# Performance work log

Measured on AMD Instinct MI355X. Metric: run time of the kernel, lower is better.

Reference implementation:

```python
"""Hybrid bidirectional encoder block (1 layer) with parallel gated token mixers and a PEER channel mixer.

Per layer l:
  h    = RMSNorm(x)
  proj = h @ W_in            single combined projection, columns partitioned into
                             [HGRN2 q | HGRN2 i | HGRN2 f_fwd | HGRN2 f_bwd | HGRN2 out-gate |
                              conv B | conv C | conv h | memory-attn q | 3 merge gates]
  A: bidirectional HGRN2 (4 heads, state 128x128, chunkwise), group RMSNorm, swish output gate
  B: short gated conv  y = B * conv3(C * h), centred depthwise width-3
  M: 4-head cross-attention into 256 memory tokens (mem)
  each branch projected to D_MODEL, merged with per-channel sigmoid gates, one output projection
  x    = x + W_out(sum_n sigmoid(g_n) * W_n(branch_n))
  x    = x + PEER(RMSNorm(x))   8 heads, product keys 128x128 -> 16384 single-neuron experts
  y    = RMSNorm_final(x)
Inputs: x (BATCH, SEQ, D_MODEL), mem (BATCH, 256, D_MODEL), per-layer weights.
Output: (BATCH, SEQ, D_MODEL).
"""
import jax, jax.numpy as jnp
from jax import lax

D_MODEL = 1024
BATCH = 16
SEQ = 2048
DEPTH = 1

EPS = 1e-6
N_MEM = 256
BRANCH_WIDTH = 512
N_BRANCH = 3
HG_HEADS = 4
HG_DK = 128
HG_DV = 128
HG_WIDTH = HG_HEADS * HG_DV
HG_CHUNK = 64
SC_WIDTH = BRANCH_WIDTH
SC_KERNEL = 3
MX_HEADS = 4
MX_HD = 128
MX_WIDTH = MX_HEADS * MX_HD
IN_SPLITS = tuple(BRANCH_WIDTH * i for i in range(1, 10))
IN_COLS = 9 * BRANCH_WIDTH + N_BRANCH * D_MODEL
PEER_HEADS = 8
PEER_NKEYS = 128
PEER_N = PEER_NKEYS * PEER_NKEYS
PEER_DQ = 256
PEER_TOPK = 16
PEER_TOKEN_BLOCK = 128


def rms_norm(x, g):
    xf = x.astype(jnp.float32)
    y = xf * lax.rsqrt(jnp.mean(xf * xf, axis=-1, keepdims=True) + EPS)
    return (y * g.astype(jnp.float32)).astype(x.dtype)


def hgrn2_chunk_scan(q, k, v, log_f):
    """Forward-direction HGRN2 recurrence in chunkwise form (float32).
    S_t = diag(f_t) S_{t-1} + k_t v_t^T,  o_t = S_t^T q_t.
    q, k, log_f: (B, S, H, DK); v: (B, S, H, DV) -> (B, S, H, DV)."""
    B, S, H, _ = q.shape
    C = HG_CHUNK
    n = S // C
    to_chunks = lambda t: t.reshape(B, n, C, H, t.shape[-1]).transpose(0, 3, 1, 2, 4)
    q, k, v, log_f = map(to_chunks, (q, k, v, log_f))
    G = jnp.cumsum(log_f, axis=3)
    G_ref = G[:, :, :, C // 2 - 1:C // 2, :]
    q_r = q * jnp.exp(G - G_ref)
    k_r = k * jnp.exp(G_ref - G)
    scores = jnp.einsum('bhncd,bhnsd->bhncs', q_r, k_r)
    mask = jnp.tril(jnp.ones((C, C), dtype=bool))
    intra = jnp.einsum('bhncs,bhnse->bhnce', jnp.where(mask, scores, 0.0), v)
    G_last = G[:, :, :, -1:, :]
    dS = jnp.einsum('bhncd,bhnce->bhnde', k * jnp.exp(G_last - G), v)
    decay = jnp.exp(G_last[:, :, :, 0, :])

    def step(S_prev, inp):
        dS_c, dec_c = inp
        return dec_c[..., None] * S_prev + dS_c, S_prev

    S0 = jnp.zeros((B, H, q.shape[-1], v.shape[-1]), jnp.float32)
    _, S_start = lax.scan(step, S0, (jnp.moveaxis(dS, 2, 0), jnp.moveaxis(decay, 2, 0)))
    S_start = jnp.moveaxis(S_start, 0, 2)
    inter = jnp.einsum('bhncd,bhnde->bhnce', q * jnp.exp(G), S_start)
    o = intra + inter
    return o.transpose(0, 2, 3, 1, 4).reshape(B, S, H, v.shape[-1])


def hgrn2_direction(q, v, z, lb, reverse):
    """One scan direction with its own forget-gate logits z and lower bound lb."""
    B, S = z.shape[:2]
    zf = z.astype(jnp.float32)
    log_f = jnp.log(lb + (1.0 - lb) * jax.nn.sigmoid(zf))
    k = (1.0 - lb) * jax.nn.sigmoid(-zf)
    heads = lambda t: t.reshape(B, S, HG_HEADS, HG_DK)
    args = (heads(q), heads(k), v.reshape(B, S, HG_HEADS, HG_DV), heads(log_f))
    if reverse:
        args = tuple(jnp.flip(t, axis=1) for t in args)
    o = hgrn2_chunk_scan(*args)
    return jnp.flip(o, axis=1) if reverse else o


def token_mixers(h, mem, w_in, lb, hg_norm_g, sc_conv_w, mem_norm_g, w_mem_kv, w_branch, w_out):
    B, S, _ = h.shape
    proj = h @ w_in
    hq, hi, hf_fwd, hf_bwd, hg, sb, sc, sh, mq, gates = jnp.split(proj, IN_SPLITS, axis=-1)

    q = jax.nn.silu(hq.astype(jnp.float32))
    v = hi.astype(jnp.float32)
    o = hgrn2_direction(q, v, hf_fwd, lb[0], False) + hgrn2_direction(q, v, hf_bwd, lb[1], True)
    o = o * lax.rsqrt(jnp.mean(o * o, axis=-1, keepdims=True) + EPS)
    y_hg = (o.reshape(B, S, HG_WIDTH) * hg_norm_g.astype(jnp.float32)
            * jax.nn.silu(hg.astype(jnp.float32))).astype(h.dtype)

    u = sc * sh
    conv = lax.conv_general_dilated(u, sc_conv_w[:, None, :], window_strides=(1,), padding='SAME',
                                    dimension_numbers=('NWC', 'WIO', 'NWC'),
                                    feature_group_count=SC_WIDTH)
    y_sc = sb * conv

    m = rms_norm(mem, mem_norm_g)
    mk, mv = jnp.split(m @ w_mem_kv, 2, axis=-1)
    qh = mq.reshape(B, S, MX_HEADS, MX_HD)
    kh = mk.reshape(B, N_MEM, MX_HEADS, MX_HD)
    vh = mv.reshape(B, N_MEM, MX_HEADS, MX_HD)
    logits = jnp.einsum('bshd,bmhd->bhsm', qh, kh).astype(jnp.float32) * (MX_HD ** -0.5)
    p = jax.nn.softmax(logits, axis=-1).astype(h.dtype)
    y_mx = jnp.einsum('bhsm,bmhd->bshd', p, vh).reshape(B, S, MX_WIDTH)

    branches = jnp.stack([y_hg, y_sc, y_mx], axis=2)
    projected = jnp.einsum('bsnc,ncd->bsnd', branches, w_branch)
    gate = jax.nn.sigmoid(gates.reshape(B, S, N_BRANCH, D_MODEL))
    merged = jnp.sum(gate * projected, axis=2)
    return merged @ w_out


def peer(h, w_q, sub_keys, u, v):
    """Product-key retrieval over PEER_N single-neuron experts."""
    B, S, D = h.shape
    T = B * S
    hf = h.reshape(T, D)
    q = (hf @ w_q).reshape(T, PEER_HEADS, 2, PEER_DQ // 2).astype(jnp.float32)
    s = jnp.einsum('thpd,hpkd->thpk', q, sub_keys.astype(jnp.float32))
    top_s, top_i = lax.top_k(s, PEER_TOPK)
    cand_s = (top_s[:, :, 0, :, None] + top_s[:, :, 1, None, :]).reshape(T, PEER_HEADS, -1)
    cand_i = (top_i[:, :, 0, :, None] * PEER_NKEYS + top_i[:, :, 1, None, :]).reshape(T, PEER_HEADS, -1)
    best_s, best_pos = lax.top_k(cand_s, PEER_TOPK)
    expert_idx = jnp.take_along_axis(cand_i, best_pos, axis=-1)
    gate = jax.nn.softmax(best_s, axis=-1).astype(h.dtype)

    nb = T // PEER_TOKEN_BLOCK

    def block(args):
        xb, idxb, gb = args
        ub = jnp.take(u, idxb, axis=0)
        act = jax.nn.gelu(jnp.einsum('td,thkd->thk', xb, ub), approximate=False)
        vb = jnp.take(v, idxb, axis=0)
        return jnp.einsum('thk,thkd->td', gb * act, vb)

    out = lax.map(block, (hf.reshape(nb, PEER_TOKEN_BLOCK, D),
                          expert_idx.reshape(nb, PEER_TOKEN_BLOCK, PEER_HEADS, PEER_TOPK),
                          gate.reshape(nb, PEER_TOKEN_BLOCK, PEER_HEADS, PEER_TOPK)))
    return out.reshape(B, S, D)


def setup_inputs(seed: int = 0) -> dict:
    key = jax.random.key(seed)
    ks = jax.random.split(key, 20)
    f32 = jnp.float32
    nrm = lambda k, shape, scale: jax.random.normal(k, shape, f32) * scale
    gain = lambda k, shape: 1.0 + 0.05 * jax.random.normal(k, shape, f32)
    return {
        "x": nrm(ks[0], (BATCH, SEQ, D_MODEL), 1.0),
        "mem": nrm(ks[1], (BATCH, N_MEM, D_MODEL), 1.0),
        "norm_mix_g": gain(ks[2], (DEPTH, D_MODEL)),
        "w_in": nrm(ks[3], (DEPTH, D_MODEL, IN_COLS), D_MODEL ** -0.5),
        "hg_lb": nrm(ks[4], (DEPTH + 1, 2, HG_WIDTH), 0.1),
        "hg_norm_g": gain(ks[5], (DEPTH, HG_WIDTH)),
        "sc_conv_w": nrm(ks[6], (DEPTH, SC_KERNEL, SC_WIDTH), SC_KERNEL ** -0.5),
        "mem_norm_g": gain(ks[7], (DEPTH, D_MODEL)),
        "w_mem_kv": nrm(ks[8], (DEPTH, D_MODEL, 2 * MX_WIDTH), D_MODEL ** -0.5),
        "w_branch": nrm(ks[9], (DEPTH, N_BRANCH, BRANCH_WIDTH, D_MODEL), BRANCH_WIDTH ** -0.5),
        "w_out": nrm(ks[10], (DEPTH, D_MODEL, D_MODEL), D_MODEL ** -0.5),
        "norm_ffn_g": gain(ks[11], (DEPTH, D_MODEL)),
        "peer_w_q": nrm(ks[12], (DEPTH, D_MODEL, PEER_HEADS * PEER_DQ), D_MODEL ** -0.5),
        "peer_sub_keys": nrm(ks[13], (DEPTH, PEER_HEADS, 2, PEER_NKEYS, PEER_DQ // 2), (PEER_DQ // 2) ** -0.5),
        "peer_u": nrm(ks[14], (DEPTH, PEER_N, D_MODEL), D_MODEL ** -0.5),
        "peer_v": nrm(ks[15], (DEPTH, PEER_N, D_MODEL), D_MODEL ** -0.5),
        "final_norm_g": gain(ks[16], (D_MODEL,)),
    }


def reference(x, mem, norm_mix_g, w_in, hg_lb, hg_norm_g, sc_conv_w, mem_norm_g, w_mem_kv,
              w_branch, w_out, norm_ffn_g, peer_w_q, peer_sub_keys, peer_u, peer_v, final_norm_g):
    lb_table = jnp.cumsum(jax.nn.softmax(hg_lb.astype(jnp.float32), axis=0), axis=0)
    for l in range(DEPTH):
        h = rms_norm(x, norm_mix_g[l])
        x = x + token_mixers(h, mem, w_in[l], lb_table[l], hg_norm_g[l], sc_conv_w[l],
                             mem_norm_g[l], w_mem_kv[l], w_branch[l], w_out[l])
        h = rms_norm(x, norm_ffn_g[l])
        x = x + peer(h, peer_w_q[l], peer_sub_keys[l], peer_u[l], peer_v[l])
    return rms_norm(x, final_norm_g)
```

## Files before the change

### kernel.hip

```cpp
#include <hip/hip_runtime.h>
#include <cstdio>
#include <cstdint>

#ifndef MK_N_LAUNCHES
#define MK_N_LAUNCHES 1
#endif

#define LAS __attribute__((address_space(3)))
#define GAS __attribute__((address_space(1)))
typedef unsigned short bf16;
typedef short bf16x8 __attribute__((ext_vector_type(8)));
typedef short s16x4 __attribute__((ext_vector_type(4)));
typedef short v4i16_t __attribute__((ext_vector_type(4)));
typedef float f32x2 __attribute__((ext_vector_type(2)));
typedef float f32x4 __attribute__((ext_vector_type(4)));
typedef float f32x16 __attribute__((ext_vector_type(16)));
typedef unsigned u32x2 __attribute__((ext_vector_type(2)));
typedef unsigned u32x4 __attribute__((ext_vector_type(4)));
typedef __bf16 bf16x2_t __attribute__((ext_vector_type(2)));
typedef GAS unsigned gu32;
#define RLX_AGENT __ATOMIC_RELAXED, __HIP_MEMORY_SCOPE_AGENT
#define DI __device__ __forceinline__

constexpr int D_MODEL = 1024, BATCH = 16, SEQ = 2048, T_ALL = BATCH * SEQ;
// ... 759 lines not shown
DI unsigned ord_key(float v, int idx) { unsigned u = __builtin_bit_cast(unsigned, v); u ^= (u >> 31) ? 0xFFFFFFFFu : 0x80000000u; return (u & 0xFFFFFF80u) | (unsigned)(127 - idx); }
DI float key_val(unsigned k) { unsigned u = k & 0xFFFFFF80u; u = (u & 0x80000000u) ? (u ^ 0x80000000u) : ~u; return __builtin_bit_cast(float, u); }
DI float dot2bf(unsigned a, unsigned b, float c) { return __builtin_amdgcn_fdot2_f32_bf16(__builtin_bit_cast(bf16x2_t, a), __builtin_bit_cast(bf16x2_t, b), c, false); }
DI float dot8(const u32x4& a, const u32x4& b, float c) { c = dot2bf(a.x, b.x, c); c = dot2bf(a.y, b.y, c); c = dot2bf(a.z, b.z, c); return dot2bf(a.w, b.w, c); }
__host__ __device__ constexpr int cand_off(int i) { return i == 0 ? 0 : i == 1 ? 16 : i == 2 ? 24 : i == 3 ? 29 : i == 4 ? 33 : i == 5 ? 36 : i == 6 ? 38 : i == 7 ? 40 : 34 + i; }
__host__ __device__ constexpr int cand_i(int c) { return c < 16 ? 0 : c < 24 ? 1 : c < 29 ? 2 : c < 33 ? 3 : c < 36 ? 4 : c < 38 ? 5 : c < 40 ? 6 : c < 42 ? 7 : c - 34; }
__host__ __device__ constexpr int cand_pos(int c) { return cand_i(c) * 16 + (c - cand_off(cand_i(c))); }

#define PEER_CE(i, j) do { const unsigned hi_ = max(k[i], k[j]), lo_ = min(k[i], k[j]); k[i] = hi_; k[j] = lo_; } while (0)
DI void peer_topk_first(const float* srow, LAS float* ssc, LAS unsigned char* six, int lane) {
    const int gq = lane >> 4, li = lane & 15;
    const float* sl = srow + (gq >> 1) * 256 + (gq & 1) * 128 + li * 8;
    f32x4 nva = *(const f32x4*)sl, nvb = *(const f32x4*)(sl + 4);
#pragma unroll 1
    for (int hp = 0; hp < 4; ++hp) {
        const f32x4 va = nva, vb = nvb;
        if (hp < 3) { nva = *(const f32x4*)(sl + 512 * (hp + 1)); nvb = *(const f32x4*)(sl + 512 * (hp + 1) + 4); }
        unsigned k[8];
        k[0] = ord_key(va.x, li * 8 + 0); k[1] = ord_key(va.y, li * 8 + 1); k[2] = ord_key(va.z, li * 8 + 2); k[3] = ord_key(va.w, li * 8 + 3);
        k[4] = ord_key(vb.x, li * 8 + 4); k[5] = ord_key(vb.y, li * 8 + 5); k[6] = ord_key(vb.z, li * 8 + 6); k[7] = ord_key(vb.w, li * 8 + 7);
        PEER_CE(0, 1); PEER_CE(2, 3); PEER_CE(4, 5); PEER_CE(6, 7); PEER_CE(0, 2); PEER_CE(1, 3); PEER_CE(4, 6); PEER_CE(5, 7); PEER_CE(1, 2); PEER_CE(5, 6);
        PEER_CE(0, 4); PEER_CE(1, 5); PEER_CE(2, 6); PEER_CE(3, 7); PEER_CE(2, 4); PEER_CE(3, 5); PEER_CE(1, 2); PEER_CE(3, 4); PEER_CE(5, 6);
        unsigned mine = 0u;
#pragma unroll
        for (int rd = 0; rd < 16; ++rd) {
            const unsigned m = row_max16(k[0]);
            mine = (li == rd) ? m : mine;
            const bool wn = (k[0] == m);
            k[0] = wn ? k[1] : k[0]; k[1] = wn ? k[2] : k[1]; k[2] = wn ? k[3] : k[2]; k[3] = wn ? k[4] : k[3];
            k[4] = wn ? k[5] : k[4]; k[5] = wn ? k[6] : k[5]; k[6] = wn ? k[7] : k[6]; k[7] = wn ? 0u : k[7];
        }
        const int o = ((2 * hp + (gq >> 1)) * 2 + (gq & 1)) * 16 + li;
        ssc[o] = key_val(mine); six[o] = (unsigned char)(127u - (mine & 127u));
    }
}
DI void peer_topk_second(const LAS float* ssc, const LAS unsigned char* six, LAS int* widx, LAS float* wgate, int lane, int emask, int hd_lo, int hd_hi) {
    const int grp = lane >> 4, li = lane & 15;
    const int ri = li <= 1 ? 0 : li <= 8 ? li - 1 : 8, j0 = li == 1 ? 8 : 0;
    const int L = li <= 2 ? 8 : li == 3 ? 5 : li == 4 ? 4 : li == 5 ? 3 : li <= 8 ? 2 : li == 9 ? 8 : 0;
    const bool tail = li >= 9;
    const unsigned tag0 = tail ? 255u - 128u : 255u - (unsigned)(16 * ri + j0), tstep = tail ? 16u : 1u;
#pragma unroll 1
    for (int hd0 = hd_lo; hd0 < hd_hi; hd0 += 4) {
        const int hd = hd0 + grp;
        const LAS float* A = ssc + (hd * 2) * 16; const LAS float* B = A + 16;
        const LAS float* xp = tail ? A + 8 : B + j0;
        const float y = tail ? B[0] : A[ri];
        const f32x4 x0 = *(const LAS f32x4*)xp, x1 = *(const LAS f32x4*)(xp + 4);
        unsigned k[8];
#pragma unroll
        for (int jj = 0; jj < 8; ++jj) { const float v = (jj < 4 ? x0[jj & 3] : x1[jj & 3]) + y; unsigned u = __builtin_bit_cast(unsigned, v); u ^= (u >> 31) ? 0xFFFFFFFFu : 0x80000000u;
            k[jj] = jj < L ? ((u & 0xFFFFFF00u) | (tag0 - (unsigned)jj * tstep)) : 0u; }
        unsigned mine = 0u;
#pragma unroll
        for (int rd = 0; rd < 16; ++rd) {
            const unsigned m = row_max16(k[0]);
            mine = (li == rd) ? m : mine;
            const bool wn = (k[0] == m);
            k[0] = wn ? k[1] : k[0]; k[1] = wn ? k[2] : k[1]; k[2] = wn ? k[3] : k[2]; k[3] = wn ? k[4] : k[3];
            k[4] = wn ? k[5] : k[4]; k[5] = wn ? k[6] : k[5]; k[6] = wn ? k[7] : k[6]; k[7] = wn ? 0u : k[7];
        }
        const int tg_ = 255 - (int)(mine & 255u), ci = tg_ >> 4, cj = tg_ & 15;
        const float cs = A[ci] + B[cj];
        const int ia = (int)six[(hd * 2) * 16 + ci], ib = (int)six[(hd * 2 + 1) * 16 + cj];
        float mx = cs; mx = fmaxf(mx, dpp_f<0xB1>(mx)); mx = fmaxf(mx, dpp_f<0x4E>(mx)); mx = fmaxf(mx, dpp_f<0x141>(mx)); mx = fmaxf(mx, dpp_f<0x140>(mx));
        const float ev = __builtin_amdgcn_exp2f((cs - mx) * 1.4426950408889634f);
        const float sum = row_sum16(ev);
        if (hd < hd_hi) { widx[hd * 16 + li] = ((ia * 128 + ib) & emask) * 512  ; wgate[hd * 16 + li] = ev * __builtin_amdgcn_rcpf(sum); }
    }
}
#undef PEER_CE

constexpr float PEER_QSTEP = 0.35f;
constexpr float PEER_U_SCALE = 32.0f / PEER_QSTEP;
constexpr float PEER_UF4_SCALE = 64.0f;
constexpr float PEER_H4_SCALE = 2.0f;
#ifndef PEER_VACT
#define PEER_VACT 8
#endif
#ifndef PROBE_VMASK
#define PROBE_VMASK 0xFFFFFFFFu
#endif
constexpr int PEER_REC_WORDS = 160;
constexpr int PEER_UW_BYTES = 19456, PEER_VW_BYTES = 16896;
static_assert(8 * PEER_UW_BYTES <= MISC_OFF && 8 * PEER_VW_BYTES <= MISC_OFF && PEER_UW_BYTES % 256 == 0 && PEER_VW_BYTES % 256 == 0, "PEER LDS map");
DI void glds16s_x4(const void* sbase, unsigned v0, unsigned v1, unsigned v2, unsigned v3, unsigned lds_dst) { unsigned keep;
    asm volatile("s_mov_b32 %0, m0\n\ts_mov_b32 m0, %6\n\ts_nop 0\n\tglobal_load_lds_dwordx4 %1, %5\n\tglobal_load_lds_dwordx4 %2, %5 offset:1024\n\tglobal_load_lds_dwordx4 %3, %5 offset:2048\n\tglobal_load_lds_dwordx4 %4, %5 offset:3072\n\ts_mov_b32 m0, %0"
                 : "=&s"(keep) : "v"(v0), "v"(v1), "v"(v2), "v"(v3), "s"(sbase), "s"(lds_dst) : "memory"); }
typedef int i32x2 __attribute__((ext_vector_type(2)));
typedef int i32x4 __attribute__((ext_vector_type(4)));
typedef int i32x8 __attribute__((ext_vector_type(8)));
#define PEER_LOADIDX(tile) do { const LAS int* ip_ = sidx + 16 * (tile) + (lane >> 5); _Pragma("unroll") for (int j_ = 0; j_ < 8; ++j_) nx[j_] = (unsigned)ip_[2 * j_]; } while (0)

DI void peer_u_phase(Frame& F, int tg) {
    F.refresh();
    __syncthreads();
    const int lane = F.lane, wv = F.wave, grp = lane >> 4;
    LAS unsigned char* wb = F.lds + wv * PEER_UW_BYTES;
    LAS float* ssc = (LAS float*)wb; LAS unsigned char* six = wb + 1024;
    LAS int* sidx = (LAS int*)(wb + 1280); LAS float* sgate = (LAS float*)(wb + 1792);
    LAS unsigned char* hrow = wb + 2304;
    LAS unsigned char* ring = wb + 3072; const unsigned ringb = (unsigned)(uintptr_t)ring;
    const unsigned char* Ub = F.ws + WS_U;
    unsigned usw[4];
#pragma unroll
    for (int q = 0; q < 4; ++q) usw[q] = 16u * (unsigned)((lane & 31) ^ (2 * q + (lane >> 5))) + (4096u - 1024u * q);
    const LAS unsigned char* uadr[4];
#pragma unroll
    for (int j = 0; j < 4; ++j) uadr[j] = ring + (lane & 15) * 512 + 64 * (j ^ ((lane & 15) >> 2)) + 16 * (grp ^ (lane & 3));
#define PEER_ISSUE8U(tile) do { const unsigned rs_ = (unsigned)__builtin_amdgcn_readfirstlane((int)(ringb + (unsigned)((tile) & 1) * 8192u)); \
        glds16s_x4(Ub - 4096, nx[0] + usw[0], nx[1] + usw[1], nx[2] + usw[2], nx[3] + usw[3], rs_); \
        glds16s_x4(Ub - 4096, nx[4] + (usw[0] ^ 128u), nx[5] + (usw[1] ^ 128u), nx[6] + (usw[2] ^ 128u), nx[7] + (usw[3] ^ 128u), rs_ + 4096u); } while (0)
    const int TSTEP = 8 * F.G;
#pragma unroll 1
    for (int tl = F.vcu + F.G * wv; tl < TG; tl += TSTEP) {
        const size_t t = (size_t)tg * TG + tl;
        const float* srow = (const float*)(F.ws + WS_S) + (size_t)tl * 2048;
        const float cssp = ((const float*)(F.ws + WS_SSP) + t * 16)[lane & 15];
        const bf16* xr = (const bf16*)(F.ws + WS_XG) + t * 1024 + 16 * lane; const u32x4 w0 = *(const u32x4*)xr, w1 = *(const u32x4*)(xr + 8);
        float tch0 = 0.f, tch2 = 0.f, tch3 = 0.f;
        if (tl + TSTEP < TG) { const size_t tn = t + TSTEP; tch0 = (srow + (size_t)TSTEP * 2048)[lane * 32];
            tch2 = ((const float*)((const bf16*)(F.ws + WS_XG) + tn * 1024))[(lane & 15) * 32]; tch3 = ((const float*)(F.ws + WS_SSP) + tn * 16)[lane & 15]; }
        peer_topk_first(srow, ssc, six, lane);
        peer_topk_second(ssc, six, sidx, sgate, lane, 16383, 0, 8);
        asm volatile("s_waitcnt lgkmcnt(0)" ::: "memory");
        unsigned nx[8];
        PEER_LOADIDX(0); PEER_ISSUE8U(0); PEER_LOADIDX(1); PEER_ISSUE8U(1); PEER_LOADIDX(2);
        const float hs = __builtin_amdgcn_rsqf(row_sum16(cssp) * (1.0f / 1024.0f) + EPS) * PEER_H4_SCALE;
        { u32x2 hq;
          hq.x = __builtin_amdgcn_cvt_scalef32_pk_fp4_f32(0u, bflo(w0[0]) * hs, bfhi(w0[0]) * hs, 1.0f, 0); hq.x = __builtin_amdgcn_cvt_scalef32_pk_fp4_f32(hq.x, bflo(w0[1]) * hs, bfhi(w0[1]) * hs, 1.0f, 1);
          hq.x = __builtin_amdgcn_cvt_scalef32_pk_fp4_f32(hq.x, bflo(w0[2]) * hs, bfhi(w0[2]) * hs, 1.0f, 2); hq.x = __builtin_amdgcn_cvt_scalef32_pk_fp4_f32(hq.x, bflo(w0[3]) * hs, bfhi(w0[3]) * hs, 1.0f, 3);
          hq.y = __builtin_amdgcn_cvt_scalef32_pk_fp4_f32(0u, bflo(w1[0]) * hs, bfhi(w1[0]) * hs, 1.0f, 0); hq.y = __builtin_amdgcn_cvt_scalef32_pk_fp4_f32(hq.y, bflo(w1[1]) * hs, bfhi(w1[1]) * hs, 1.0f, 1);
          hq.y = __builtin_amdgcn_cvt_scalef32_pk_fp4_f32(hq.y, bflo(w1[2]) * hs, bfhi(w1[2]) * hs, 1.0f, 2); hq.y = __builtin_amdgcn_cvt_scalef32_pk_fp4_f32(hq.y, bflo(w1[3]) * hs, bfhi(w1[3]) * hs, 1.0f, 3);
          *(LAS u32x2*)(hrow + 8 * lane) = hq; }
        i32x4 hA[8];
#pragma unroll
        for (int ks = 0; ks < 8; ++ks) hA[ks] = *(const LAS i32x4*)(hrow + 64 * ks + 16 * grp);
        float dotA = 0.f, dotB = 0.f;
#pragma unroll 1
        for (int tt = 0; tt < 8; ++tt) {
            const int rp = (tt & 1) * 8192;
            if (tt < 7) asm volatile("s_waitcnt vmcnt(8)" ::: "memory"); else asm volatile("s_waitcnt vmcnt(0)" ::: "memory");
            f32x4 acc = {0.f, 0.f, 0.f, 0.f};
#pragma unroll
            for (int ks = 0; ks < 8; ++ks) { const i32x4 b_ = *(const LAS i32x4*)(uadr[ks & 3] + rp + 256 * (ks >> 2));
                const i32x8 b8_ = {b_.x, b_.y, b_.z, b_.w, 0, 0, 0, 0};
                const i32x8 a8_ = {hA[ks].x, hA[ks].y, hA[ks].z, hA[ks].w, 0, 0, 0, 0};
                acc = __builtin_amdgcn_mfma_scale_f32_16x16x128_f8f6f4(a8_, b8_, acc, 4  , 4  , 0, 127, 0, 127); }
            dotA = (tt == grp) ? acc[0] : dotA; dotB = (tt == grp + 4) ? acc[0] : dotB;
            __builtin_amdgcn_sched_barrier(0);
            if (tt < 6) { PEER_ISSUE8U(tt + 2); PEER_LOADIDX((tt + 3) & 7); }
            __builtin_amdgcn_sched_barrier(0);
        }
        const float ascale = 1.0f / (PEER_H4_SCALE * PEER_UF4_SCALE);
        unsigned loA, hiA, loB, hiB; float bscA, bscB;
        { const float av = dotA * ascale, bv = dotB * ascale;
          const float cA = sgate[lane] * (0.5f * av * (1.0f + erff(av * 0.70710678118654752f))), cB = sgate[64 + lane] * (0.5f * bv * (1.0f + erff(bv * 0.70710678118654752f)));
          const float mxA = __builtin_bit_cast(float, row_max16(__builtin_bit_cast(unsigned, fabsf(cA)))), mxB = __builtin_bit_cast(float, row_max16(__builtin_bit_cast(unsigned, fabsf(cB))));
          const float qsA = mxA > 0.f ? 7.0f * __builtin_amdgcn_rcpf(mxA) : 0.f, qsB = mxB > 0.f ? 7.0f * __builtin_amdgcn_rcpf(mxB) : 0.f;
          const unsigned cqA = ((unsigned)(int)__builtin_rintf(cA * qsA) & 15u) << (4 * (lane & 7)), cqB = ((unsigned)(int)__builtin_rintf(cB * qsB) & 15u) << (4 * (lane & 7));
          loA = (lane & 8) ? 0u : cqA; hiA = (lane & 8) ? cqA : 0u; loB = (lane & 8) ? 0u : cqB; hiB = (lane & 8) ? cqB : 0u;
          loA |= dpp_u<0xB1>(loA); loA |= dpp_u<0x4E>(loA); loA |= dpp_u<0x141>(loA); loA |= dpp_u<0x140>(loA);
          hiA |= dpp_u<0xB1>(hiA); hiA |= dpp_u<0x4E>(hiA); hiA |= dpp_u<0x141>(hiA); hiA |= dpp_u<0x140>(hiA);
          loB |= dpp_u<0xB1>(loB); loB |= dpp_u<0x4E>(loB); loB |= dpp_u<0x141>(loB); loB |= dpp_u<0x140>(loB);
          hiB |= dpp_u<0xB1>(hiB); hiB |= dpp_u<0x4E>(hiB); hiB |= dpp_u<0x141>(hiB); hiB |= dpp_u<0x140>(hiB);
          bscA = mxA * (1.0f / 7.0f); bscB = mxB * (1.0f / 7.0f); }
        unsigned* rec = (unsigned*)(F.ws + WS_PL) + t * PEER_REC_WORDS;
        rec[lane] = (unsigned)sidx[lane]; rec[64 + lane] = (unsigned)sidx[64 + lane];
        if ((lane & 15) == 0) { rec[128 + grp] = loA; rec[132 + grp] = loB; rec[136 + grp] = hiA; rec[140 + grp] = hiB; rec[144 + grp] = __builtin_bit_cast(unsigned, bscA); rec[148 + grp] = __builtin_bit_cast(unsigned, bscB); }
        asm volatile("" :: "v"(tch0), "v"(tch2), "v"(tch3));
    }
#undef PEER_ISSUE8U
}

DI void peer_v_phase(Frame& F, int tg, bool dry) {
    F.refresh();
    __syncthreads();
    const int lane = F.lane, wv = F.wave;
    LAS unsigned char* wb = F.lds + wv * PEER_VW_BYTES;
    LAS int* sidx = (LAS int*)wb;
    LAS unsigned char* ring = wb + 512; const unsigned ringb = (unsigned)(uintptr_t)ring;
    const unsigned char* Vb = F.ws + WS_V;
    const int a16 = (lane ^ 16) << 2, a32 = (lane ^ 32) << 2;
    unsigned usw[4];
#pragma unroll
    for (int q = 0; q < 4; ++q) usw[q] = 16u * (unsigned)((lane & 31) ^ (2 * q + (lane >> 5))) + (4096u - 1024u * q);
#define PEER_ISSUE8V(tile) do { const unsigned rs_ = (unsigned)__builtin_amdgcn_readfirstlane((int)(ringb + (unsigned)((tile) & 1) * 8192u)); \
        glds16s_x4(Vb - 4096, nx[0] + usw[0], nx[1] + usw[1], nx[2] + usw[2], nx[3] + usw[3], rs_); \
        glds16s_x4(Vb - 4096, nx[4] + (usw[0] ^ 128u), nx[5] + (usw[1] ^ 128u), nx[6] + (usw[2] ^ 128u), nx[7] + (usw[3] ^ 128u), rs_ + 4096u); } while (0)
    unsigned vxo[8];
#pragma unroll
    for (int l = 0; l < 8; ++l) vxo[l] = 32u * (unsigned)(l ^ ((lane & 15) >> 1));
    const LAS unsigned char* rowb0 = ring + (lane & 15) * 512 + 16 * (((lane >> 5) ^ lane) & 1) + 8 * ((lane >> 4) & 1);
    float gf[16];
#pragma unroll
    for (int cb = 0; cb < 16; ++cb) gf[cb] = F.final_norm_g[lane + 64 * cb];
    const int TSTEP = PEER_VACT * F.G;
    if (wv >= PEER_VACT) return;
    unsigned pi0 = 0u, pi1 = 0u, pcw = 0u; float px[16];
#define PEER_VFETCH(tl_) do { const size_t t_ = (size_t)tg * TG + (tl_); const unsigned* rec_ = (const unsigned*)(F.ws + WS_PL) + t_ * PEER_REC_WORDS; pi0 = rec_[lane]; pi1 = rec_[64 + lane]; pcw = rec_[128 + (lane & 31)]; \
        const float* xo_ = F.out + t_ * 1024 + lane; _Pragma("unroll") for (int cb = 0; cb < 16; ++cb) px[cb] = xo_[64 * cb]; } while (0)
    { const int tl0 = F.vcu + F.G * wv; if (tl0 < TG) PEER_VFETCH(tl0); else {
#pragma unroll
        for (int cb = 0; cb < 16; ++cb) px[cb] = 0.f; } }
#pragma unroll 1
    for (int tl = F.vcu + F.G * wv; tl < TG; tl += TSTEP) {
        const size_t t = (size_t)tg * TG + tl;
        const unsigned cw = pcw; float xa[16];
#pragma unroll
        for (int cb = 0; cb < 16; ++cb) xa[cb] = px[cb];
        sidx[lane] = (int)(dry ? pi0 & PROBE_VMASK : pi0); sidx[64 + lane] = (int)(dry ? pi1 & PROBE_VMASK : pi1);
        if (tl + TSTEP < TG) PEER_VFETCH(tl + TSTEP);
        asm volatile("s_waitcnt lgkmcnt(0)" ::: "memory");
        unsigned nx[8];
        PEER_LOADIDX(0); PEER_ISSUE8V(0); PEER_LOADIDX(1); PEER_ISSUE8V(1); PEER_LOADIDX(2);
        float oacc[16];
#pragma unroll
        for (int cb = 0; cb < 16; ++cb) oacc[cb] = 0.f;
#pragma unroll 1
        for (int vb = 0; vb < 8; ++vb) {
            if (vb < 7) asm volatile("s_waitcnt vmcnt(8)" ::: "memory"); else asm volatile("s_waitcnt vmcnt(0)" ::: "memory");
            const int clo = __builtin_amdgcn_readlane((int)cw, vb), chi = __builtin_amdgcn_readlane((int)cw, 8 + vb);
            const float bsc = __builtin_bit_cast(float, __builtin_amdgcn_readlane((int)cw, 16 + vb));
            const LAS unsigned char* rowp = rowb0 + (vb & 1) * 8192;
#pragma unroll
            for (int cb = 0; cb < 16; ++cb) {
                const i32x2 tr = __builtin_amdgcn_ds_read_tr4_b64_v2i32((LAS i32x2*)(rowp + vxo[cb & 7] + 256 * (cb >> 3)));
                const int ai = __builtin_amdgcn_sdot8(chi, tr.y, __builtin_amdgcn_sdot8(clo, tr.x, 0, false), false);
                oacc[cb] += (float)ai * bsc;
            }
            if (vb < 6) { PEER_ISSUE8V(vb + 2); PEER_LOADIDX((vb + 3) & 7); }
        }
        float* xo = dry ? (float*)(F.ws + WS_PROJ + (128u << 20)) + (size_t)tl * 1024 + lane : F.out + t * 1024 + lane;
        float ss = 0.f;
#pragma unroll
        for (int cb = 0; cb < 16; ++cb) { xa[cb] = xa[cb] + oacc[cb] * (1.0f / PEER_U_SCALE); ss += xa[cb] * xa[cb]; }
        ss = row_sum16(ss); ss += bperm_f(a16, ss); ss += bperm_f(a32, ss);
        const float rf = __builtin_amdgcn_rsqf(ss * (1.0f / 1024.0f) + EPS);
#pragma unroll
        for (int cb = 0; cb < 16; ++cb) xo[64 * cb] = xa[cb] * rf * gf[cb];
    }
#undef PEER_VFETCH
#undef PEER_ISSUE8V
}
#undef PEER_LOADIDX

DI void convert_uv(Frame& F, int part, int nparts, int cu, int ncu) {
    F.refresh();
    const int gt = cu * 512 + F.tid, NGT = ncu * 512, per = (2 * 16384 * 64) / nparts;
    for (int id = part * per + gt; id < (part + 1) * per; id += NGT) {
        const int which = id >> 20, off = (id & ((1 << 20) - 1)) * 16;
        const float* src = (which ? F.peer_v : F.peer_u) + off; unsigned char* dst = F.ws + (which ? WS_V : WS_U) + off / 2;
        u32x2 o;
        if (which == 0) {
#pragma unroll
            for (int q = 0; q < 2; ++q) { const f32x4 v0 = *(const f32x4*)(src + 8 * q) * PEER_UF4_SCALE, v1 = *(const f32x4*)(src + 8 * q + 4) * PEER_UF4_SCALE;
                unsigned pk = __builtin_amdgcn_cvt_scalef32_pk_fp4_f32(0u, v0.x, v0.y, 1.0f, 0); pk = __builtin_amdgcn_cvt_scalef32_pk_fp4_f32(pk, v0.z, v0.w, 1.0f, 1);
                pk = __builtin_amdgcn_cvt_scalef32_pk_fp4_f32(pk, v1.x, v1.y, 1.0f, 2); pk = __builtin_amdgcn_cvt_scalef32_pk_fp4_f32(pk, v1.z, v1.w, 1.0f, 3); o[q] = pk; }
        } else {
#pragma unroll
            for (int q = 0; q < 2; ++q) { const f32x4 v0 = *(const f32x4*)(src + 8 * q) * PEER_U_SCALE, v1 = *(const f32x4*)(src + 8 * q + 4) * PEER_U_SCALE; unsigned pk = 0u;
#pragma unroll
                for (int k = 0; k < 4; ++k) { pk |= ((unsigned)(int)__builtin_rintf(fminf(fmaxf(v0[k], -7.f), 7.f)) & 15u) << (4 * k); pk |= ((unsigned)(int)__builtin_rintf(fminf(fmaxf(v1[k], -7.f), 7.f)) & 15u) << (16 + 4 * k); }
                o[q] = pk; }
        }
        *(u32x2*)dst = o;
    }
}

constexpr int N_PHASES = 21;
struct Args { const float* in[17]; float* out; unsigned char* ws; int ph_lo, ph_hi; };

__global__ void __launch_bounds__(NWAVES * 64, 2) fwd_kernel(Args args) {
    extern __shared__ __attribute__((aligned(16))) unsigned char lds_raw[];
    Frame F;
    F.lds = (LAS unsigned char*)lds_raw;
    F.tid = threadIdx.x; F.lane = F.tid & 63; F.wave = __builtin_amdgcn_readfirstlane(F.tid >> 6);
    F.G = gridDim.x; { const int bx = blockIdx.x; F.vcu = (F.G % 8 == 0) ? (bx % 8) * (F.G / 8) + bx / 8 : bx; }
    F.x = args.in[0]; F.mem = args.in[1]; F.norm_mix_g = args.in[2]; F.w_in = args.in[3]; F.hg_lb = args.in[4]; F.hg_norm_g = args.in[5]; F.sc_conv_w = args.in[6];
    F.mem_norm_g = args.in[7]; F.w_mem_kv = args.in[8]; F.w_branch = args.in[9]; F.w_out = args.in[10]; F.norm_ffn_g = args.in[11]; F.peer_w_q = args.in[12];
    F.peer_sub_keys = args.in[13]; F.peer_u = args.in[14]; F.peer_v = args.in[15]; F.final_norm_g = args.in[16];
    F.out = args.out; F.ws = args.ws;
    volatile LAS unsigned* MISC = (volatile LAS unsigned*)(F.lds + MISC_OFF);
    for (int u = F.tid; u < (LDS_BYTES - MISC_OFF) / 4; u += NWAVES * 64) MISC[u] = 0u;
    __syncthreads();
    unsigned* barw = (unsigned*)(F.ws + WS_CTL) + CW_BAR;
    XcdBarrier bar; bar.bar = barw; bar.x = 0; bar.st = nullptr;
    const bool one_launch = (args.ph_hi - args.ph_lo) > 1;
    if (one_launch) bar = xcd_barrier_post(barw, MISC + 8);
    const int lo = args.ph_lo, hi = args.ph_hi;
#define IN(k) (lo <= (k) && (k) < hi)
#ifndef PMASK
#define PMASK 0x3ff
#endif
#define PC_(c) ((PMASK >> (c)) & 1)
#ifndef REP_MASK
#define REP_MASK 0
#endif
#define REPS(c) for (int rep_ = 0; rep_ < 1 + 2 * ((REP_MASK >> (c)) & 1); ++rep_)
#define SEAM(k) do { if (IN(k) && IN((k) + 1)) xcd_barrier(bar); } while (0)
    unsigned char* ws = F.ws;
    const int G = F.G, cid = (int)blockIdx.x;

    if (PC_(0) && IN(0)) { REPS(0) p0_prologue(F); } SEAM(0);

#pragma unroll 1
    for (int g = 0; g < NGRP; ++g) {
        const int pb = 1 + 6 * g;
        if (PC_(1) && IN(pb)) REPS(1) {
            pg8::InOrder S; S.init(TG, PC, G, cid); S.H = (const char*)(ws + WS_XG) + (size_t)g * TG * 1024 * 2; S.Win = (const char*)(ws + WS_WIN); S.Mn = (const char*)(ws + WS_MN); S.Wkv = (const char*)(ws + WS_WKV); S.n_extra = (g == 0) ? 64 : 0;
            pg8::EpiIn E{(bf16*)(ws + WS_PROJ), (bf16*)(ws + WS_KMEM), (bf16*)(ws + WS_VT)};
            pg8::gemm_phase<pg8::EpiIn, pg8::InOrder, true, true>(F.lds, pg8::Gemm{1024, 1024, 1024}, S, E);
            if (cid >= 128) convert_uv(F, g, NGRP, cid - 128, G - 128);
        } SEAM(pb);
// ... 59 lines not shown
```

Measured before the change: 2.069 ms.

## Split PEER U-phase into producer top-k waves and consumer MFMA waves with LDS flags

The PEER U-phase now uses warp specialization. Waves 0-3 compute the product-key top-k and publish the index and gate lists into double-buffered LDS slots guarded by flags. Waves 4-7 quantize the activation row, stream the selected U rows through a deeper 4-tile ring, and run the FP4 MFMA dot products. Separately, the V-phase prefetch of the next token's record and residual is moved later in the loop, with vmcnt waits adjusted to match. The aim is to overlap the top-k work with the memory-bound gather. The cost is half as many waves doing each role, plus spin-waiting on LDS flags.

```diff
diff --git a/kernel.hip b/kernel.hip
--- a/kernel.hip
+++ b/kernel.hip
@@ -865,8 +865,8 @@
 #define PROBE_VMASK 0xFFFFFFFFu
 #endif
 constexpr int PEER_REC_WORDS = 160;
-constexpr int PEER_UW_BYTES = 19456, PEER_VW_BYTES = 16896;
-static_assert(8 * PEER_UW_BYTES <= MISC_OFF && 8 * PEER_VW_BYTES <= MISC_OFF && PEER_UW_BYTES % 256 == 0 && PEER_VW_BYTES % 256 == 0, "PEER LDS map");
+constexpr int PEER_VW_BYTES = 16896;
+static_assert(8 * PEER_VW_BYTES <= MISC_OFF && PEER_VW_BYTES % 256 == 0, "PEER LDS map");
 DI void glds16s_x4(const void* sbase, unsigned v0, unsigned v1, unsigned v2, unsigned v3, unsigned lds_dst) { unsigned keep;
     asm volatile("s_mov_b32 %0, m0\n\ts_mov_b32 m0, %6\n\ts_nop 0\n\tglobal_load_lds_dwordx4 %1, %5\n\tglobal_load_lds_dwordx4 %2, %5 offset:1024\n\tglobal_load_lds_dwordx4 %3, %5 offset:2048\n\tglobal_load_lds_dwordx4 %4, %5 offset:3072\n\ts_mov_b32 m0, %0"
                  : "=&s"(keep) : "v"(v0), "v"(v1), "v"(v2), "v"(v3), "s"(sbase), "s"(lds_dst) : "memory"); }
@@ -875,85 +875,112 @@
 typedef int i32x8 __attribute__((ext_vector_type(8)));
 #define PEER_LOADIDX(tile) do { const LAS int* ip_ = sidx + 16 * (tile) + (lane >> 5); _Pragma("unroll") for (int j_ = 0; j_ < 8; ++j_) nx[j_] = (unsigned)ip_[2 * j_]; } while (0)
 
+constexpr int PEER_URT = 4;
+constexpr int PEER_USLOT_OFF = 0, PEER_UFLAG_OFF = 8192, PEER_ULIST_OFF = 8256, PEER_UHROW_OFF = 13376, PEER_URING_OFF = 15616, PEER_URING_BYTES = PEER_URT * 8192;
+static_assert(PEER_ULIST_OFF + 4 * 1280 <= PEER_UHROW_OFF && PEER_UHROW_OFF + 4 * 512 <= PEER_URING_OFF && PEER_URING_OFF % 256 == 0 && PEER_URING_OFF + 4 * PEER_URING_BYTES <= MISC_OFF, "PEER U-phase LDS map");
 DI void peer_u_phase(Frame& F, int tg) {
     F.refresh();
     __syncthreads();
     const int lane = F.lane, wv = F.wave, grp = lane >> 4;
-    LAS unsigned char* wb = F.lds + wv * PEER_UW_BYTES;
-    LAS float* ssc = (LAS float*)wb; LAS unsigned char* six = wb + 1024;
-    LAS int* sidx = (LAS int*)(wb + 1280); LAS float* sgate = (LAS float*)(wb + 1792);
-    LAS unsigned char* hrow = wb + 2304;
-    LAS unsigned char* ring = wb + 3072; const unsigned ringb = (unsigned)(uintptr_t)ring;
-    const unsigned char* Ub = F.ws + WS_U;
-    unsigned usw[4];
-#pragma unroll
-    for (int q = 0; q < 4; ++q) usw[q] = 16u * (unsigned)((lane & 31) ^ (2 * q + (lane >> 5))) + (4096u - 1024u * q);
-    const LAS unsigned char* uadr[4];
-#pragma unroll
-    for (int j = 0; j < 4; ++j) uadr[j] = ring + (lane & 15) * 512 + 64 * (j ^ ((lane & 15) >> 2)) + 16 * (grp ^ (lane & 3));
-#define PEER_ISSUE8U(tile) do { const unsigned rs_ = (unsigned)__builtin_amdgcn_readfirstlane((int)(ringb + (unsigned)((tile) & 1) * 8192u)); \
-        glds16s_x4(Ub - 4096, nx[0] + usw[0], nx[1] + usw[1], nx[2] + usw[2], nx[3] + usw[3], rs_); \
-        glds16s_x4(Ub - 4096, nx[4] + (usw[0] ^ 128u), nx[5] + (usw[1] ^ 128u), nx[6] + (usw[2] ^ 128u), nx[7] + (usw[3] ^ 128u), rs_ + 4096u); } while (0)
-    const int TSTEP = 8 * F.G;
+    volatile LAS unsigned* flags = (volatile LAS unsigned*)(F.lds + PEER_UFLAG_OFF);
+    if (F.tid < 8) flags[F.tid] = 0u;
+    __syncthreads();
+    const int pr = wv & 3, TSTEP = 4 * F.G;
+    if (wv < 4) {
+        LAS float* ssc = (LAS float*)(F.lds + PEER_ULIST_OFF + pr * 1280); LAS unsigned char* six = F.lds + PEER_ULIST_OFF + pr * 1280 + 1024;
+        int k = 0;
 #pragma unroll 1
-    for (int tl = F.vcu + F.G * wv; tl < TG; tl += TSTEP) {
-        const size_t t = (size_t)tg * TG + tl;
-        const float* srow = (const float*)(F.ws + WS_S) + (size_t)tl * 2048;
-        const float cssp = ((const float*)(F.ws + WS_SSP) + t * 16)[lane & 15];
-        const bf16* xr = (const bf16*)(F.ws + WS_XG) + t * 1024 + 16 * lane; const u32x4 w0 = *(const u32x4*)xr, w1 = *(const u32x4*)(xr + 8);
-        float tch0 = 0.f, tch2 = 0.f, tch3 = 0.f;
-        if (tl + TSTEP < TG) { const size_t tn = t + TSTEP; tch0 = (srow + (size_t)TSTEP * 2048)[lane * 32];
-            tch2 = ((const float*)((const bf16*)(F.ws + WS_XG) + tn * 1024))[(lane & 15) * 32]; tch3 = ((const float*)(F.ws + WS_SSP) + tn * 16)[lane & 15]; }
-        peer_topk_first(srow, ssc, six, lane);
-        peer_topk_second(ssc, six, sidx, sgate, lane, 16383, 0, 8);
-        asm volatile("s_waitcnt lgkmcnt(0)" ::: "memory");
-        unsigned nx[8];
-        PEER_LOADIDX(0); PEER_ISSUE8U(0); PEER_LOADIDX(1); PEER_ISSUE8U(1); PEER_LOADIDX(2);
-        const float hs = __builtin_amdgcn_rsqf(row_sum16(cssp) * (1.0f / 1024.0f) + EPS) * PEER_H4_SCALE;
-        { u32x2 hq;
-          hq.x = __builtin_amdgcn_cvt_scalef32_pk_fp4_f32(0u, bflo(w0[0]) * hs, bfhi(w0[0]) * hs, 1.0f, 0); hq.x = __builtin_amdgcn_cvt_scalef32_pk_fp4_f32(hq.x, bflo(w0[1]) * hs, bfhi(w0[1]) * hs, 1.0f, 1);
-          hq.x = __builtin_amdgcn_cvt_scalef32_pk_fp4_f32(hq.x, bflo(w0[2]) * hs, bfhi(w0[2]) * hs, 1.0f, 2); hq.x = __builtin_amdgcn_cvt_scalef32_pk_fp4_f32(hq.x, bflo(w0[3]) * hs, bfhi(w0[3]) * hs, 1.0f, 3);
-          hq.y = __builtin_amdgcn_cvt_scalef32_pk_fp4_f32(0u, bflo(w1[0]) * hs, bfhi(w1[0]) * hs, 1.0f, 0); hq.y = __builtin_amdgcn_cvt_scalef32_pk_fp4_f32(hq.y, bflo(w1[1]) * hs, bfhi(w1[1]) * hs, 1.0f, 1);
-          hq.y = __builtin_amdgcn_cvt_scalef32_pk_fp4_f32(hq.y, bflo(w1[2]) * hs, bfhi(w1[2]) * hs, 1.0f, 2); hq.y = __builtin_amdgcn_cvt_scalef32_pk_fp4_f32(hq.y, bflo(w1[3]) * hs, bfhi(w1[3]) * hs, 1.0f, 3);
-          *(LAS u32x2*)(hrow + 8 * lane) = hq; }
-        i32x4 hA[8];
-#pragma unroll
-        for (int ks = 0; ks < 8; ++ks) hA[ks] = *(const LAS i32x4*)(hrow + 64 * ks + 16 * grp);
-        float dotA = 0.f, dotB = 0.f;
+        for (int tl = F.vcu + F.G * pr; tl < TG; tl += TSTEP, ++k) {
+            const float* srow = (const float*)(F.ws + WS_S) + (size_t)tl * 2048;
+            float tch0 = 0.f;
+            if (tl + TSTEP < TG) tch0 = (srow + (size_t)TSTEP * 2048)[lane * 32];
+            peer_topk_first(srow, ssc, six, lane);
+            const int slot = 2 * pr + (k & 1);
+            while (flags[slot] != 0u) __builtin_amdgcn_s_sleep(2);
+            asm volatile("" ::: "memory");
+            peer_topk_second(ssc, six, (LAS int*)(F.lds + PEER_USLOT_OFF + slot * 1024), (LAS float*)(F.lds + PEER_USLOT_OFF + slot * 1024 + 512), lane, 16383, 0, 8);
+            asm volatile("s_waitcnt lgkmcnt(0)" :: "v"(tch0) : "memory");
+            if (lane == 0) flags[slot] = 1u;
+        }
+    } else {
+        LAS unsigned char* hrow = F.lds + PEER_UHROW_OFF + pr * 512;
+        LAS unsigned char* ring = F.lds + PEER_URING_OFF + pr * PEER_URING_BYTES; const unsigned ringb = (unsigned)(uintptr_t)ring;
+        const unsigned char* Ub = F.ws + WS_U;
+        unsigned usw[4];
+#pragma unroll
+        for (int q = 0; q < 4; ++q) usw[q] = 16u * (unsigned)((lane & 31) ^ (2 * q + (lane >> 5))) + (4096u - 1024u * q);
+        const LAS unsigned char* uadr[4];
+#pragma unroll
+        for (int j = 0; j < 4; ++j) uadr[j] = ring + (lane & 15) * 512 + 64 * (j ^ ((lane & 15) >> 2)) + 16 * (grp ^ (lane & 3));
+#define PEER_ISSUE8U(tile) do { const unsigned rs_ = (unsigned)__builtin_amdgcn_readfirstlane((int)(ringb + (unsigned)((tile) % PEER_URT) * 8192u)); \
+            glds16s_x4(Ub - 4096, nx[0] + usw[0], nx[1] + usw[1], nx[2] + usw[2], nx[3] + usw[3], rs_); \
+            glds16s_x4(Ub - 4096, nx[4] + (usw[0] ^ 128u), nx[5] + (usw[1] ^ 128u), nx[6] + (usw[2] ^ 128u), nx[7] + (usw[3] ^ 128u), rs_ + 4096u); } while (0)
+        float nssp = 0.f; u32x4 nw0 = {0u, 0u, 0u, 0u}, nw1 = {0u, 0u, 0u, 0u};
+#define PEER_ALOAD(tl_) do { const size_t t_ = (size_t)tg * TG + (tl_); nssp = ((const float*)(F.ws + WS_SSP) + t_ * 16)[lane & 15]; \
+            const bf16* xr_ = (const bf16*)(F.ws + WS_XG) + t_ * 1024 + 16 * lane; nw0 = *(const u32x4*)xr_; nw1 = *(const u32x4*)(xr_ + 8); } while (0)
+        const int tl0 = F.vcu + F.G * pr;
+        if (tl0 < TG) PEER_ALOAD(tl0);
+        int k = 0;
 #pragma unroll 1
-        for (int tt = 0; tt < 8; ++tt) {
-            const int rp = (tt & 1) * 8192;
-            if (tt < 7) asm volatile("s_waitcnt vmcnt(8)" ::: "memory"); else asm volatile("s_waitcnt vmcnt(0)" ::: "memory");
-            f32x4 acc = {0.f, 0.f, 0.f, 0.f};
-#pragma unroll
-            for (int ks = 0; ks < 8; ++ks) { const i32x4 b_ = *(const LAS i32x4*)(uadr[ks & 3] + rp + 256 * (ks >> 2));
-                const i32x8 b8_ = {b_.x, b_.y, b_.z, b_.w, 0, 0, 0, 0};
-                const i32x8 a8_ = {hA[ks].x, hA[ks].y, hA[ks].z, hA[ks].w, 0, 0, 0, 0};
-                acc = __builtin_amdgcn_mfma_scale_f32_16x16x128_f8f6f4(a8_, b8_, acc, 4  , 4  , 0, 127, 0, 127); }
-            dotA = (tt == grp) ? acc[0] : dotA; dotB = (tt == grp + 4) ? acc[0] : dotB;
-            __builtin_amdgcn_sched_barrier(0);
-            if (tt < 6) { PEER_ISSUE8U(tt + 2); PEER_LOADIDX((tt + 3) & 7); }
-            __builtin_amdgcn_sched_barrier(0);
+        for (int tl = tl0; tl < TG; tl += TSTEP, ++k) {
+            const size_t t = (size_t)tg * TG + tl;
+            const float hs = __builtin_amdgcn_rsqf(row_sum16(nssp) * (1.0f / 1024.0f) + EPS) * PEER_H4_SCALE;
+            { const u32x4 w0 = nw0, w1 = nw1; u32x2 hq;
+              hq.x = __builtin_amdgcn_cvt_scalef32_pk_fp4_f32(0u, bflo(w0[0]) * hs, bfhi(w0[0]) * hs, 1.0f, 0); hq.x = __builtin_amdgcn_cvt_scalef32_pk_fp4_f32(hq.x, bflo(w0[1]) * hs, bfhi(w0[1]) * hs, 1.0f, 1);
+              hq.x = __builtin_amdgcn_cvt_scalef32_pk_fp4_f32(hq.x, bflo(w0[2]) * hs, bfhi(w0[2]) * hs, 1.0f, 2); hq.x = __builtin_amdgcn_cvt_scalef32_pk_fp4_f32(hq.x, bflo(w0[3]) * hs, bfhi(w0[3]) * hs, 1.0f, 3);
+              hq.y = __builtin_amdgcn_cvt_scalef32_pk_fp4_f32(0u, bflo(w1[0]) * hs, bfhi(w1[0]) * hs, 1.0f, 0); hq.y = __builtin_amdgcn_cvt_scalef32_pk_fp4_f32(hq.y, bflo(w1[1]) * hs, bfhi(w1[1]) * hs, 1.0f, 1);
+              hq.y = __builtin_amdgcn_cvt_scalef32_pk_fp4_f32(hq.y, bflo(w1[2]) * hs, bfhi(w1[2]) * hs, 1.0f, 2); hq.y = __builtin_amdgcn_cvt_scalef32_pk_fp4_f32(hq.y, bflo(w1[3]) * hs, bfhi(w1[3]) * hs, 1.0f, 3);
+              *(LAS u32x2*)(hrow + 8 * lane) = hq; }
+            i32x4 hA[8];
+#pragma unroll
+            for (int ks = 0; ks < 8; ++ks) hA[ks] = *(const LAS i32x4*)(hrow + 64 * ks + 16 * grp);
+            if (tl + TSTEP < TG) PEER_ALOAD(tl + TSTEP);
+            const int slot = 2 * pr + (k & 1);
+            const LAS int* sidx = (const LAS int*)(F.lds + PEER_USLOT_OFF + slot * 1024); const LAS float* sgate = (const LAS float*)(F.lds + PEER_USLOT_OFF + slot * 1024 + 512);
+            while (flags[slot] != 1u) __builtin_amdgcn_s_sleep(2);
+            asm volatile("" ::: "memory");
+            unsigned nx[8];
+#pragma unroll
+            for (int tt = 0; tt < PEER_URT; ++tt) { PEER_LOADIDX(tt); PEER_ISSUE8U(tt); }
+            PEER_LOADIDX(PEER_URT);
+            float dotA = 0.f, dotB = 0.f;
+#pragma unroll 1
+            for (int tt = 0; tt < 8; ++tt) {
+                const int rp = (tt % PEER_URT) * 8192, left = 7 - tt < PEER_URT - 1 ? 7 - tt : PEER_URT - 1;
+                if (left >= 3) asm volatile("s_waitcnt vmcnt(24)" ::: "memory"); else if (left == 2) asm volatile("s_waitcnt vmcnt(16)" ::: "memory"); else if (left == 1) asm volatile("s_waitcnt vmcnt(8)" ::: "memory"); else asm volatile("s_waitcnt vmcnt(0)" ::: "memory");
+                f32x4 acc = {0.f, 0.f, 0.f, 0.f};
+#pragma unroll
+                for (int ks = 0; ks < 8; ++ks) { const i32x4 b_ = *(const LAS i32x4*)(uadr[ks & 3] + rp + 256 * (ks >> 2));
+                    const i32x8 b8_ = {b_.x, b_.y, b_.z, b_.w, 0, 0, 0, 0};
+                    const i32x8 a8_ = {hA[ks].x, hA[ks].y, hA[ks].z, hA[ks].w, 0, 0, 0, 0};
+                    acc = __builtin_amdgcn_mfma_scale_f32_16x16x128_f8f6f4(a8_, b8_, acc, 4  , 4  , 0, 127, 0, 127); }
+                dotA = (tt == grp) ? acc[0] : dotA; dotB = (tt == grp + 4) ? acc[0] : dotB;
+                __builtin_amdgcn_sched_barrier(0);
+                if (tt + PEER_URT < 8) { PEER_ISSUE8U(tt + PEER_URT); PEER_LOADIDX((tt + PEER_URT + 1) & 7); }
+                __builtin_amdgcn_sched_barrier(0);
+            }
+            const float ascale = 1.0f / (PEER_H4_SCALE * PEER_UF4_SCALE);
+            unsigned loA, hiA, loB, hiB; float bscA, bscB;
+            { const float av = dotA * ascale, bv = dotB * ascale;
+              const float cA = sgate[lane] * (0.5f * av * (1.0f + erff(av * 0.70710678118654752f))), cB = sgate[64 + lane] * (0.5f * bv * (1.0f + erff(bv * 0.70710678118654752f)));
+              const float mxA = __builtin_bit_cast(float, row_max16(__builtin_bit_cast(unsigned, fabsf(cA)))), mxB = __builtin_bit_cast(float, row_max16(__builtin_bit_cast(unsigned, fabsf(cB))));
+              const float qsA = mxA > 0.f ? 7.0f * __builtin_amdgcn_rcpf(mxA) : 0.f, qsB = mxB > 0.f ? 7.0f * __builtin_amdgcn_rcpf(mxB) : 0.f;
+              const unsigned cqA = ((unsigned)(int)__builtin_rintf(cA * qsA) & 15u) << (4 * (lane & 7)), cqB = ((unsigned)(int)__builtin_rintf(cB * qsB) & 15u) << (4 * (lane & 7));
+              loA = (lane & 8) ? 0u : cqA; hiA = (lane & 8) ? cqA : 0u; loB = (lane & 8) ? 0u : cqB; hiB = (lane & 8) ? cqB : 0u;
+              loA |= dpp_u<0xB1>(loA); loA |= dpp_u<0x4E>(loA); loA |= dpp_u<0x141>(loA); loA |= dpp_u<0x140>(loA);
+              hiA |= dpp_u<0xB1>(hiA); hiA |= dpp_u<0x4E>(hiA); hiA |= dpp_u<0x141>(hiA); hiA |= dpp_u<0x140>(hiA);
+              loB |= dpp_u<0xB1>(loB); loB |= dpp_u<0x4E>(loB); loB |= dpp_u<0x141>(loB); loB |= dpp_u<0x140>(loB);
+              hiB |= dpp_u<0xB1>(hiB); hiB |= dpp_u<0x4E>(hiB); hiB |= dpp_u<0x141>(hiB); hiB |= dpp_u<0x140>(hiB);
+              bscA = mxA * (1.0f / 7.0f); bscB = mxB * (1.0f / 7.0f); }
+            unsigned* rec = (unsigned*)(F.ws + WS_PL) + t * PEER_REC_WORDS;
+            rec[lane] = (unsigned)sidx[lane]; rec[64 + lane] = (unsigned)sidx[64 + lane];
+            if ((lane & 15) == 0) { rec[128 + grp] = loA; rec[132 + grp] = loB; rec[136 + grp] = hiA; rec[140 + grp] = hiB; rec[144 + grp] = __builtin_bit_cast(unsigned, bscA); rec[148 + grp] = __builtin_bit_cast(unsigned, bscB); }
+            asm volatile("s_waitcnt lgkmcnt(0)" ::: "memory");
+            if (lane == 0) flags[slot] = 0u;
         }
-        const float ascale = 1.0f / (PEER_H4_SCALE * PEER_UF4_SCALE);
-        unsigned loA, hiA, loB, hiB; float bscA, bscB;
-        { const float av = dotA * ascale, bv = dotB * ascale;
-          const float cA = sgate[lane] * (0.5f * av * (1.0f + erff(av * 0.70710678118654752f))), cB = sgate[64 + lane] * (0.5f * bv * (1.0f + erff(bv * 0.70710678118654752f)));
-          const float mxA = __builtin_bit_cast(float, row_max16(__builtin_bit_cast(unsigned, fabsf(cA)))), mxB = __builtin_bit_cast(float, row_max16(__builtin_bit_cast(unsigned, fabsf(cB))));
-          const float qsA = mxA > 0.f ? 7.0f * __builtin_amdgcn_rcpf(mxA) : 0.f, qsB = mxB > 0.f ? 7.0f * __builtin_amdgcn_rcpf(mxB) : 0.f;
-          const unsigned cqA = ((unsigned)(int)__builtin_rintf(cA * qsA) & 15u) << (4 * (lane & 7)), cqB = ((unsigned)(int)__builtin_rintf(cB * qsB) & 15u) << (4 * (lane & 7));
-          loA = (lane & 8) ? 0u : cqA; hiA = (lane & 8) ? cqA : 0u; loB = (lane & 8) ? 0u : cqB; hiB = (lane & 8) ? cqB : 0u;
-          loA |= dpp_u<0xB1>(loA); loA |= dpp_u<0x4E>(loA); loA |= dpp_u<0x141>(loA); loA |= dpp_u<0x140>(loA);
-          hiA |= dpp_u<0xB1>(hiA); hiA |= dpp_u<0x4E>(hiA); hiA |= dpp_u<0x141>(hiA); hiA |= dpp_u<0x140>(hiA);
-          loB |= dpp_u<0xB1>(loB); loB |= dpp_u<0x4E>(loB); loB |= dpp_u<0x141>(loB); loB |= dpp_u<0x140>(loB);
-          hiB |= dpp_u<0xB1>(hiB); hiB |= dpp_u<0x4E>(hiB); hiB |= dpp_u<0x141>(hiB); hiB |= dpp_u<0x140>(hiB);
-          bscA = mxA * (1.0f / 7.0f); bscB = mxB * (1.0f / 7.0f); }
-        unsigned* rec = (unsigned*)(F.ws + WS_PL) + t * PEER_REC_WORDS;
-        rec[lane] = (unsigned)sidx[lane]; rec[64 + lane] = (unsigned)sidx[64 + lane];
-        if ((lane & 15) == 0) { rec[128 + grp] = loA; rec[132 + grp] = loB; rec[136 + grp] = hiA; rec[140 + grp] = hiB; rec[144 + grp] = __builtin_bit_cast(unsigned, bscA); rec[148 + grp] = __builtin_bit_cast(unsigned, bscB); }
-        asm volatile("" :: "v"(tch0), "v"(tch2), "v"(tch3));
-    }
+#undef PEER_ALOAD
 #undef PEER_ISSUE8U
+    }
 }
 
 DI void peer_v_phase(Frame& F, int tg, bool dry) {
@@ -993,7 +1020,6 @@
 #pragma unroll
         for (int cb = 0; cb < 16; ++cb) xa[cb] = px[cb];
         sidx[lane] = (int)(dry ? pi0 & PROBE_VMASK : pi0); sidx[64 + lane] = (int)(dry ? pi1 & PROBE_VMASK : pi1);
-        if (tl + TSTEP < TG) PEER_VFETCH(tl + TSTEP);
         asm volatile("s_waitcnt lgkmcnt(0)" ::: "memory");
         unsigned nx[8];
         PEER_LOADIDX(0); PEER_ISSUE8V(0); PEER_LOADIDX(1); PEER_ISSUE8V(1); PEER_LOADIDX(2);
@@ -1002,7 +1028,7 @@
         for (int cb = 0; cb < 16; ++cb) oacc[cb] = 0.f;
 #pragma unroll 1
         for (int vb = 0; vb < 8; ++vb) {
-            if (vb < 7) asm volatile("s_waitcnt vmcnt(8)" ::: "memory"); else asm volatile("s_waitcnt vmcnt(0)" ::: "memory");
+            if (vb < 6) asm volatile("s_waitcnt vmcnt(8)" ::: "memory"); else if (vb == 6) asm volatile("s_waitcnt vmcnt(27)" ::: "memory"); else asm volatile("s_waitcnt vmcnt(19)" ::: "memory");
             const int clo = __builtin_amdgcn_readlane((int)cw, vb), chi = __builtin_amdgcn_readlane((int)cw, 8 + vb);
             const float bsc = __builtin_bit_cast(float, __builtin_amdgcn_readlane((int)cw, 16 + vb));
             const LAS unsigned char* rowp = rowb0 + (vb & 1) * 8192;
@@ -1013,6 +1039,7 @@
                 oacc[cb] += (float)ai * bsc;
             }
             if (vb < 6) { PEER_ISSUE8V(vb + 2); PEER_LOADIDX((vb + 3) & 7); }
+            if (vb == 5) { const int tn_ = tl + TSTEP < TG ? tl + TSTEP : tl; PEER_VFETCH(tn_); }
         }
         float* xo = dry ? (float*)(F.ws + WS_PROJ + (128u << 20)) + (size_t)tl * 1024 + lane : F.out + t * 1024 + lane;
         float ss = 0.f;
```

After: 2.064 ms. About the same (-0.2%).
